# Optimization experiments

Measured on AMD Instinct MI355X. Metric: run time of the kernel, lower is better.

Reference implementation:

```python
import jax, jax.numpy as jnp
from jax import lax

D_MODEL = 1024
BATCH = 2
SEQ = 8192
DEPTH = 2
DEC_BATCH = 128
DEC_SEQ = 8
PAST_LEN = 8192

RWKV_HEAD = 64
RWKV_HEADS = D_MODEL // RWKV_HEAD
DECAY_LORA = 64
ICL_LORA = 64
GN_EPS = 64e-5
ATT_HEAD_DIM = 64
ATT_HEADS = D_MODEL // ATT_HEAD_DIM
ATT_KV_HEADS = 4
ATT_GROUP = ATT_HEADS // ATT_KV_HEADS
WINDOW = 128
BLOCK = WINDOW
ATT_SCALE = ATT_HEAD_DIM ** -0.5
NEG = -1e30
N_A = (DEPTH + 1) // 2
N_B = DEPTH // 2
ALPHA = (2 * DEPTH) ** 0.25
BETA = (8 * DEPTH) ** -0.25
LN_EPS = 1e-5


def layer_norm(x, g, b):
    xf = x.astype(jnp.float32)
    mu = jnp.mean(xf, -1, keepdims=True)
    var = jnp.mean(jnp.square(xf - mu), -1, keepdims=True)
    return ((xf - mu) * lax.rsqrt(var + LN_EPS) * g.astype(jnp.float32) + b.astype(jnp.float32)).astype(x.dtype)


def rwkv7_mixer(x, shift_prev, wkv0, mu, w_in, w0, w1, w2, a0, a1, a2, k_k, k_a, r_k, gn_g, gn_b, w_out):
    B, T, D = x.shape
    H, N = RWKV_HEADS, RWKV_HEAD
    f32 = jnp.float32
    x_prev = jnp.concatenate([shift_prev[:, None, :].astype(x.dtype), x[:, :-1]], axis=1)
    xx = x_prev - x
    xs = x[None] + xx[None] * mu[:, None, None, :]
    rkvg = jnp.einsum('pbtd,pde->pbte', xs[:4], w_in)
    r, k, v, g = rkvg[0], rkvg[1], rkvg[2], rkvg[3]
    wl = (w0 + jnp.tanh(xs[4] @ w1) @ w2).astype(f32)
    decay = jnp.exp(-jnp.exp(-jax.nn.softplus(-wl) - 0.5))
    a = jax.nn.sigmoid((a0 + (xs[5] @ a1) @ a2).astype(f32))
    heads = lambda t: t.reshape(B, T, H, N)
    kk = heads(k.astype(f32) * k_k.astype(f32))
    kk = kk / jnp.maximum(jnp.sqrt(jnp.sum(kk * kk, -1, keepdims=True)), 1e-12)
    kf = k.astype(f32) * (1.0 + (a - 1.0) * k_a.astype(f32))
    rh, kh, vh, ah, wh = heads(r.astype(f32)), heads(kf), heads(v.astype(f32)), heads(a), heads(decay)
    seq = (jnp.moveaxis(rh, 1, 0), jnp.moveaxis(wh, 1, 0), jnp.moveaxis(kh, 1, 0),
           jnp.moveaxis(vh, 1, 0), jnp.moveaxis(kk, 1, 0), jnp.moveaxis(kk * ah, 1, 0))

    def step(S, inp):
        r_t, w_t, k_t, v_t, kk_t, b_t = inp
        sa = jnp.einsum('bhvk,bhk->bhv', S, kk_t)
        S = S * w_t[:, :, None, :] - sa[..., None] * b_t[:, :, None, :] + v_t[..., None] * k_t[:, :, None, :]
        return S, jnp.einsum('bhvk,bhk->bhv', S, r_t)

    S_fin, ys = lax.scan(step, wkv0.astype(f32), seq)
    y = jnp.moveaxis(ys, 0, 1)
    m = jnp.mean(y, -1, keepdims=True)
    var = jnp.mean(jnp.square(y - m), -1, keepdims=True)
    y = (y - m) * lax.rsqrt(var + GN_EPS) * gn_g.astype(f32).reshape(H, N) + gn_b.astype(f32).reshape(H, N)
    y = y + jnp.sum(rh * kh * r_k.astype(f32), -1, keepdims=True) * vh
    out = (y.reshape(B, T, D).astype(x.dtype) * jax.nn.silu(g)) @ w_out
    return out, x[:, -1], S_fin.astype(x.dtype)


def swa_project(x, w_in):
    B, T, _ = x.shape
    HQ, HKV = ATT_HEADS * ATT_HEAD_DIM, ATT_KV_HEADS * ATT_HEAD_DIM
    z = x @ w_in
    q = z[..., :HQ].reshape(B, T, ATT_KV_HEADS, ATT_GROUP, ATT_HEAD_DIM)
    k = z[..., HQ:HQ + HKV].reshape(B, T, ATT_KV_HEADS, ATT_HEAD_DIM)
    v = z[..., HQ + HKV:HQ + 2 * HKV].reshape(B, T, ATT_KV_HEADS, ATT_HEAD_DIM)
    gate = z[..., HQ + 2 * HKV:]
    return q, k, v, gate


def alibi_slopes():
    h = jnp.arange(1, ATT_HEADS + 1, dtype=jnp.float32)
    return jnp.exp2(-8.0 * h / ATT_HEADS).reshape(ATT_KV_HEADS, ATT_GROUP)


def window_attend(q, k, v, q_pos, k_pos, sinks):
    s = jnp.einsum('bnqhgd,bnshd->bnhgqs', q, k, preferred_element_type=jnp.float32) * ATT_SCALE
    dist = q_pos[:, :, None] - k_pos[:, None, :]
    live = (dist >= 0) & (dist < WINDOW) & (k_pos[:, None, :] >= 0)
    s = s - alibi_slopes()[None, None, :, :, None, None] * dist.astype(jnp.float32)[None, :, None, None]
    s = jnp.where(live[None, :, None, None], s, NEG)
    sink = jnp.broadcast_to(sinks.astype(jnp.float32).reshape(ATT_KV_HEADS, ATT_GROUP)[None, None, :, :, None, None],
                            s.shape[:-1] + (1,))
    p = jax.nn.softmax(jnp.concatenate([s, sink], -1), axis=-1)[..., :-1]
    return jnp.einsum('bnhgqs,bnshd->bnqhgd', p.astype(v.dtype), v)


def swa_prompt(x, w_in, sinks, w_out):
    B, T, _ = x.shape
    nb = T // BLOCK
    q, k, v, gate = swa_project(x, w_in)
    qb = q.reshape(B, nb, BLOCK, ATT_KV_HEADS, ATT_GROUP, ATT_HEAD_DIM)
    kb = k.reshape(B, nb, BLOCK, ATT_KV_HEADS, ATT_HEAD_DIM)
    vb = v.reshape(B, nb, BLOCK, ATT_KV_HEADS, ATT_HEAD_DIM)
    band = lambda t: jnp.concatenate([jnp.concatenate([jnp.zeros_like(t[:, :1]), t[:, :-1]], 1), t], 2)
    pos = jnp.arange(T, dtype=jnp.int32).reshape(nb, BLOCK)
    k_pos = jnp.concatenate([pos - BLOCK, pos], 1)
    o = window_attend(qb, band(kb), band(vb), pos, k_pos, sinks).reshape(B, T, -1)
    out = (o * jax.nn.silu(gate)) @ w_out
    keep = min(WINDOW, T)
    return out, k[:, T - keep:], v[:, T - keep:]


def swa_sample(x, buf_k, buf_v, w_in, sinks, w_out):
    B, T, _ = x.shape
    wb = buf_k.shape[1]
    q, k, v, gate = swa_project(x, w_in)
    keys = jnp.concatenate([buf_k.astype(k.dtype), k], 1)
    vals = jnp.concatenate([buf_v.astype(v.dtype), v], 1)
    q_pos = PAST_LEN + jnp.arange(T, dtype=jnp.int32)
    k_pos = jnp.concatenate([PAST_LEN - wb + jnp.arange(wb, dtype=jnp.int32), q_pos])
    o = window_attend(q[:, None], keys[:, None], vals[:, None], q_pos[None], k_pos[None], sinks)[:, 0]
    out = (o.reshape(B, T, -1) * jax.nn.silu(gate)) @ w_out
    return out, keys[:, T:], vals[:, T:]


def setup_inputs(seed: int = 0) -> dict:
    key = jax.random.key(seed)
    ks = jax.random.split(key, 26)
    f32 = jnp.float32
    D, H, N = D_MODEL, RWKV_HEADS, RWKV_HEAD
    HQ, HKV = ATT_HEADS * ATT_HEAD_DIM, ATT_KV_HEADS * ATT_HEAD_DIM
    wb = min(WINDOW, PAST_LEN)
    nrm = lambda k, shape, s: s * jax.random.normal(k, shape, f32)
    att_cols = jnp.concatenate([jnp.ones((HQ + HKV,), f32), jnp.full((HKV,), BETA, f32), jnp.ones((HQ,), f32)])
    return {
        'x_prompt': nrm(ks[0], (BATCH, SEQ, D), 1.0),
        'x_sample': nrm(ks[1], (DEC_BATCH, DEC_SEQ, D), 1.0),
        'state_wkv': nrm(ks[2], (N_A, DEC_BATCH, H, N, N), 0.3),
        'state_shift': nrm(ks[3], (N_A, DEC_BATCH, D), 1.0),
        'cache_win_k': nrm(ks[4], (N_B, DEC_BATCH, wb, ATT_KV_HEADS, ATT_HEAD_DIM), 1.0),
        'cache_win_v': nrm(ks[5], (N_B, DEC_BATCH, wb, ATT_KV_HEADS, ATT_HEAD_DIM), 1.0),
        'ln_g': 1.0 + nrm(ks[6], (DEPTH, D), 0.05),
        'ln_b': nrm(ks[7], (DEPTH, D), 0.02),
        'rwkv_mu': jax.random.uniform(ks[8], (N_A, 6, D), f32),
        'rwkv_w_in': nrm(ks[9], (N_A, 4, D, D), D ** -0.5) * jnp.array([1.0, 1.0, BETA, 1.0], f32)[None, :, None, None],
        'rwkv_w0': jax.random.uniform(ks[10], (N_A, D), f32, -6.0, 1.0),
        'rwkv_w1': nrm(ks[11], (N_A, D, DECAY_LORA), D ** -0.5),
        'rwkv_w2': nrm(ks[12], (N_A, DECAY_LORA, D), 0.5 * DECAY_LORA ** -0.5),
        'rwkv_a0': nrm(ks[13], (N_A, D), 0.3),
        'rwkv_a1': nrm(ks[14], (N_A, D, ICL_LORA), D ** -0.5),
        'rwkv_a2': nrm(ks[15], (N_A, ICL_LORA, D), 0.5 * ICL_LORA ** -0.5),
        'rwkv_k_k': 0.85 + nrm(ks[16], (N_A, D), 0.05),
        'rwkv_k_a': 1.0 + nrm(ks[17], (N_A, D), 0.05),
        'rwkv_r_k': nrm(ks[18], (N_A, H, N), 0.1),
        'rwkv_gn_g': 1.0 + nrm(ks[19], (N_A, D), 0.05),
        'rwkv_gn_b': nrm(ks[20], (N_A, D), 0.02),
        'rwkv_w_out': nrm(ks[21], (N_A, D, D), BETA * D ** -0.5),
        'att_w_in': nrm(ks[22], (N_B, D, 2 * HQ + 2 * HKV), D ** -0.5) * att_cols,
        'att_sinks': nrm(ks[23], (N_B, ATT_HEADS), 1.0),
        'att_w_out': nrm(ks[24], (N_B, HQ, D), BETA * HQ ** -0.5),
    }


def reference(x_prompt, x_sample, state_wkv, state_shift, cache_win_k, cache_win_v, ln_g, ln_b,
              rwkv_mu, rwkv_w_in, rwkv_w0, rwkv_w1, rwkv_w2, rwkv_a0, rwkv_a1, rwkv_a2, rwkv_k_k,
              rwkv_k_a, rwkv_r_k, rwkv_gn_g, rwkv_gn_b, rwkv_w_out, att_w_in, att_sinks, att_w_out):
    xp, xs = x_prompt, x_sample
    bp = xp.shape[0]
    wkv_p, sh_p, wk_p, wv_p = [], [], [], []
    wkv_s, sh_s, wk_s, wv_s = [], [], [], []
    for i in range(DEPTH):
        j = i // 2
        if i % 2 == 0:
            prm = (rwkv_mu[j], rwkv_w_in[j], rwkv_w0[j], rwkv_w1[j], rwkv_w2[j], rwkv_a0[j], rwkv_a1[j],
                   rwkv_a2[j], rwkv_k_k[j], rwkv_k_a[j], rwkv_r_k[j], rwkv_gn_g[j], rwkv_gn_b[j], rwkv_w_out[j])
            zero_shift = jnp.zeros((bp, D_MODEL), xp.dtype)
            zero_wkv = jnp.zeros((bp, RWKV_HEADS, RWKV_HEAD, RWKV_HEAD), xp.dtype)
            dp, shp, Sp = rwkv7_mixer(xp, zero_shift, zero_wkv, *prm)
            ds, shs, Ss = rwkv7_mixer(xs, state_shift[j], state_wkv[j], *prm)
            wkv_p.append(Sp); sh_p.append(shp); wkv_s.append(Ss); sh_s.append(shs)
        else:
            dp, kp, vp = swa_prompt(xp, att_w_in[j], att_sinks[j], att_w_out[j])
            ds, ksn, vsn = swa_sample(xs, cache_win_k[j], cache_win_v[j], att_w_in[j], att_sinks[j], att_w_out[j])
            wk_p.append(kp); wv_p.append(vp); wk_s.append(ksn); wv_s.append(vsn)
        xp = layer_norm(ALPHA * xp + dp, ln_g[i], ln_b[i])
        xs = layer_norm(ALPHA * xs + ds, ln_g[i], ln_b[i])
    new_wkv_prompt = jnp.stack(wkv_p)
    new_shift_prompt = jnp.stack(sh_p)
    new_win_k_prompt = jnp.stack(wk_p)
    new_win_v_prompt = jnp.stack(wv_p)
    new_wkv_sample = jnp.stack(wkv_s)
    new_shift_sample = jnp.stack(sh_s)
    new_win_k_sample = jnp.stack(wk_s)
    new_win_v_sample = jnp.stack(wv_s)
    return (xp, xs, new_wkv_prompt, new_shift_prompt, new_win_k_prompt, new_win_v_prompt,
            new_wkv_sample, new_shift_sample, new_win_k_sample, new_win_v_sample)
```

## Files before the change

kernel.hip:

```cpp
#include <hip/hip_runtime.h>
#include <hip/hip_cooperative_groups.h>
#include <stdint.h>
#include <cstdio>
namespace cg = cooperative_groups;

#ifndef PHMASK
#define PHMASK 0xFFF
#endif
#ifndef PROBE
#define PROBE 0
#endif
#ifndef REPMASK
#define REPMASK 0
#endif
#ifndef MULTI_LAUNCH
#define MULTI_LAUNCH 0
#endif

typedef unsigned short bf16_t;
typedef _Float16 f16_t;
typedef __attribute__((ext_vector_type(8))) short bf16x8;
typedef __attribute__((ext_vector_type(4))) float f32x4;
typedef __attribute__((ext_vector_type(4))) unsigned u32x4;

#define DM 1024
#define NTOK 17408
#define NPR 16384
#define TP 8192
#define NC 32
#define CL 256
#define NBH 32
#define ALPHA_F 1.41421356237f
#define SMEM_BYTES (56 * 1024)
#define NPHASE 12

#define OUT_Y 0
#define OUT_WKV_P 17825792
#define OUT_SH_P 17956864
#define OUT_WK_P 17958912
#define OUT_WV_P 18024448
#define OUT_WKV_S 18089984
#define OUT_SH_S 26478592
#define OUT_WK_S 26609664
#define OUT_WV_S 30803968

struct Params {
  const float *x_prompt, *x_sample, *state_wkv, *state_shift, *cache_k, *cache_v, *ln_g, *ln_b;
  const float *mu, *w_in, *w0, *w1, *w2, *a0, *a1, *a2, *k_k, *k_a, *r_k, *gn_g, *gn_b, *w_out;
  const float *att_w_in, *att_sinks, *att_w_out;
  float* out;
  unsigned* bar;
  bf16_t *WtIn0, *W2t, *A2t, *WtOut0, *WtIn1, *WtOut1;
  bf16_t *XB, *XXB;
  bf16_t *Rb, *Kb, *Vb, *Gb;
  bf16_t *H1, *H2, *MU16;
  int phase_begin, phase_end;
};

typedef __bf16 hbf2 __attribute__((ext_vector_type(2)));
typedef float f32x2_ __attribute__((ext_vector_type(2)));
__device__ __forceinline__ unsigned pack2(float a, float b) {
  const f32x2_ v = {a, b};
  return __builtin_bit_cast(unsigned, __builtin_convertvector(v, hbf2));
}
__device__ __forceinline__ bf16_t f2bf(float f) { return (bf16_t)(pack2(f, 0.f) & 0xffffu); }
__device__ __forceinline__ float bf2f(bf16_t h) { return __uint_as_float(((unsigned)h) << 16); }
__device__ __forceinline__ float wave_sum(float x) {
#pragma unroll
  for (int o = 32; o >= 1; o >>= 1) x += __shfl_xor(x, o);
  return x;
}
__device__ __forceinline__ float wave_max(float x) {
#pragma unroll
  for (int o = 32; o >= 1; o >>= 1) x = fmaxf(x, __shfl_xor(x, o));
  return x;
}
__device__ __forceinline__ float quad_sum(float x) {
  x += __builtin_bit_cast(float, __builtin_amdgcn_update_dpp(0, __builtin_bit_cast(int, x), 0xB1, 0xF, 0xF, true));
  x += __builtin_bit_cast(float, __builtin_amdgcn_update_dpp(0, __builtin_bit_cast(int, x), 0x4E, 0xF, 0xF, true));
  return x;
}
__device__ __forceinline__ float sigmoidf_(float x) { return 1.f / (1.f + __expf(-x)); }
__device__ __forceinline__ const float* xin_row(const Params& P, int m) {
  return (m < NPR) ? (P.x_prompt + (size_t)m * DM) : (P.x_sample + (size_t)(m - NPR) * DM);
}

#define XB_TMO      128
#define XB_XCNT(j)  (256  + 64 * (j))
#define XB_XSUB(j)  (1280 + 64 * (j))
#define XB_XGEN(j)  (2304 + 64 * (j))
#define XB_TOP      3328
#define XB_TOPGEN   3392
#define XCD_BAR_WORDS 3456
#define XB_SPIN_CAP (1u << 22)
#define LAS __attribute__((address_space(3)))
__device__ __forceinline__ unsigned xb_ld(unsigned* p) { return __hip_atomic_load(p, __ATOMIC_RELAXED, __HIP_MEMORY_SCOPE_AGENT); }
__device__ __forceinline__ unsigned xb_add(unsigned* p, unsigned v) { return __hip_atomic_fetch_add(p, v, __ATOMIC_RELAXED, __HIP_MEMORY_SCOPE_AGENT); }
__device__ __forceinline__ unsigned xb_xcc_id() { return (unsigned)__builtin_amdgcn_s_getreg((3 << 11) | 20) & 0xFu; }
#define XB_SPIN(cond, bar) do { unsigned _sp = 0; while (cond) { __builtin_amdgcn_s_sleep(1); \
    if ((++_sp & 255u) == 0u) { if (xb_ld(&(bar)[XB_TMO])) break; if (_sp > XB_SPIN_CAP) { atomicAdd(&(bar)[XB_TMO], 1u); break; } } } } while (0)
struct XcdBarrier { unsigned* bar; unsigned x; volatile LAS unsigned* st; };
__device__ __forceinline__ XcdBarrier xcd_barrier_post(unsigned* bar, volatile LAS unsigned* st) {
  XcdBarrier b; b.bar = bar; b.x = xb_xcc_id(); b.st = st;
  if (threadIdx.x == 0) (void)xb_add(&bar[XB_XCNT(b.x)], 1u);
  return b;
}
__device__ __forceinline__ void xcd_barrier_complete(unsigned* bar, unsigned x, unsigned& nloc, unsigned& nx) {
  const unsigned G = gridDim.x * gridDim.y * gridDim.z;
  unsigned sum, cnt, mine, sp = 0u;
  for (;;) {
    sum = 0u; cnt = 0u; mine = 0u;
#pragma unroll
    for (unsigned j = 0; j < 16; ++j) { const unsigned c = xb_ld(&bar[XB_XCNT(j)]); sum += c; cnt += (c > 0u) ? 1u : 0u; mine = (j == x) ? c : mine; }
    if (sum == G) break;
    __builtin_amdgcn_s_sleep(1);
    if ((++sp & 255u) == 0u) { if (xb_ld(&bar[XB_TMO])) break; if (sp > XB_SPIN_CAP) { atomicAdd(&bar[XB_TMO], 1u); break; } }
// ... 7 lines not shown
    unsigned* bar = b.bar;
    __builtin_amdgcn_s_waitcnt(0);
    unsigned nloc = b.st[0], nx = b.st[1];
    if (nloc == 0u) { xcd_barrier_complete(bar, b.x, nloc, nx); b.st[0] = nloc; b.st[1] = nx; }
    const unsigned old = xb_add(&bar[XB_XSUB(b.x)], 1u);
    const unsigned gen = old / nloc;
    if (old + 1u == (gen + 1u) * nloc) {
      __builtin_amdgcn_fence(__ATOMIC_RELEASE, "agent");
      asm volatile("s_waitcnt vmcnt(0)" ::: "memory");
      const unsigned og = xb_add(&bar[XB_TOP], 1u);
      const unsigned tg = og / nx;
      if (og + 1u == (tg + 1u) * nx) xb_add(&bar[XB_TOPGEN], 1u);
      else XB_SPIN(xb_ld(&bar[XB_TOPGEN]) == tg, bar);
      __builtin_amdgcn_fence(__ATOMIC_ACQUIRE, "agent");
      xb_add(&bar[XB_XGEN(b.x)], 1u);
      asm volatile("s_waitcnt vmcnt(0)" ::: "memory");
    } else {
      XB_SPIN(xb_ld(&bar[XB_XGEN(b.x)]) == gen, bar);
      __builtin_amdgcn_fence(__ATOMIC_ACQUIRE, "agent");
      asm volatile("s_waitcnt vmcnt(0)" ::: "memory");
    }
  }
  __syncthreads();
}

__device__ __forceinline__ unsigned short f2h_bits(float f) { const _Float16 h = (_Float16)f; return __builtin_bit_cast(unsigned short, h); }
__device__ __forceinline__ unsigned pack2h(float a, float b) { return (unsigned)f2h_bits(a) | ((unsigned)f2h_bits(b) << 16); }
__device__ __forceinline__ void transpose_tile(const float* __restrict__ src, int ld, int k0, int n0, bf16_t* __restrict__ dst, int ldd, float* tile, bool half = false) {
  const int t = threadIdx.x;
  {
    const int n = t & 63, kq = t >> 6;
#pragma unroll 4
    for (int i = 0; i < 16; i++) { const int k = i * 4 + kq; tile[k * 65 + n] = src[(size_t)(k0 + k) * ld + n0 + n]; }
  }
  __syncthreads();
  {
    const int k = t & 63, nq = t >> 6;
#pragma unroll 4
    for (int i = 0; i < 16; i++) { const int n2 = i * 4 + nq; const float v_ = tile[k * 65 + n2]; dst[(size_t)(n0 + n2) * ldd + k0 + k] = half ? f2h_bits(v_) : f2bf(v_); }
  }
  __syncthreads();
}

__device__ __forceinline__ void phase_prep(const Params& P, unsigned char* smem, int bid, int nb) {
  float* tile = (float*)smem;
  const int t = threadIdx.x;
  const int NITEMS = 2242 + 4352 + 130;
  for (int id = bid; id < NITEMS; id += nb) {
    if (id < 1024) { const int p = id >> 8, r = id & 255; transpose_tile(P.w_in + (size_t)p * DM * DM, DM, (r >> 4) * 64, (r & 15) * 64, P.WtIn0 + (size_t)p * DM * DM, DM, tile, true); }
    else if (id < 1040) transpose_tile(P.w1, 64, (id - 1024) * 64, 0, P.WtIn0 + (size_t)4096 * DM, DM, tile, true);
    else if (id < 1056) transpose_tile(P.a1, 64, (id - 1040) * 64, 0, P.WtIn0 + (size_t)4224 * DM, DM, tile, true);
    else if (id < 1072) transpose_tile(P.w2, DM, 0, (id - 1056) * 64, P.W2t, 64, tile);
    else if (id < 1088) transpose_tile(P.a2, DM, 0, (id - 1072) * 64, P.A2t, 64, tile);
    else if (id < 1344) { const int r = id - 1088; transpose_tile(P.w_out, DM, (r >> 4) * 64, (r & 15) * 64, P.WtOut0, DM, tile); }
    else if (id < 1984) { const int r = id - 1344; transpose_tile(P.att_w_in, 2560, (r / 40) * 64, (r % 40) * 64, P.WtIn1, DM, tile); }
    else if (id < 2240) { const int r = id - 1984; transpose_tile(P.att_w_out, DM, (r >> 4) * 64, (r & 15) * 64, P.WtOut1, DM, tile); }
    else if (id < 2242) {
      uint4* z = (uint4*)(P.WtIn0 + (size_t)(id == 2240 ? 4160 : 4288) * DM);
      for (int i = t; i < 8192; i += 256) z[i] = make_uint4(0, 0, 0, 0);
      if (id == 2240) for (int i = t; i < 6 * DM; i += 256) P.MU16[i] = f2h_bits(P.mu[i]);
    } else if (id < 2242 + 4352) {
      const int it = id - 2242;
#pragma unroll
      for (int q = 0; q < 4; q++) {
        const int m = it * 4 + q;
        const float4 x = ((const float4*)xin_row(P, m))[t];
        float4 pv = make_float4(0.f, 0.f, 0.f, 0.f);
        if (m < NPR) { if ((m & (TP - 1)) != 0) pv = ((const float4*)xin_row(P, m - 1))[t]; }
        else { const int ms = m - NPR; if ((ms & 7) != 0) pv = ((const float4*)xin_row(P, m - 1))[t]; else pv = ((const float4*)(P.state_shift + (size_t)(ms >> 3) * DM))[t]; }
        uint2 xb, xxb;
        xb.x = pack2h(x.x, x.y); xb.y = pack2h(x.z, x.w);
        xxb.x = pack2h(pv.x - x.x, pv.y - x.y); xxb.y = pack2h(pv.z - x.z, pv.w - x.w);
        ((uint2*)(P.XB + (size_t)m * DM))[t] = xb;
        ((uint2*)(P.XXB + (size_t)m * DM))[t] = xxb;
      }
    } else {
      const int r = id - (2242 + 4352);
      if (r < 2) ((float4*)(P.out + OUT_SH_P + (size_t)r * DM))[t] = ((const float4*)(P.x_prompt + ((size_t)r * TP + TP - 1) * DM))[t];
      else { const int b = r - 2; ((float4*)(P.out + OUT_SH_S + (size_t)b * DM))[t] = ((const float4*)(P.x_sample + ((size_t)b * 8 + 7) * DM))[t]; }
    }
  }
}

#define LDB 40
typedef _Float16 f16x8 __attribute__((ext_vector_type(8)));
typedef _Float16 f16x2 __attribute__((ext_vector_type(2)));
__device__ __forceinline__ unsigned xs16(unsigned x, unsigned d, unsigned m) {
  const f16x2 r = __builtin_elementwise_fma(__builtin_bit_cast(f16x2, d), __builtin_bit_cast(f16x2, m), __builtin_bit_cast(f16x2, x));
  return __builtin_bit_cast(unsigned, r);
}
template <int MODE>
__device__ __forceinline__ void gemm_tile(const Params& P, unsigned char* smem, int mt, int nt) {
  constexpr int KT = (MODE == 2) ? 1 : 16;
  bf16_t* Asb[2]; bf16_t* Bsb[2];
  Asb[0] = (bf16_t*)smem; Bsb[0] = Asb[0] + 128 * LDB; Asb[1] = Bsb[0] + 128 * LDB; Bsb[1] = Asb[1] + 128 * LDB;
  const int t = threadIdx.x, lane = t & 63, w = t >> 6;
  const int wm = w >> 1, wn = w & 1;
  const int g = lane >> 4, lc = lane & 15;
  const int lr = t >> 2, lc4 = t & 3;
  const int m0 = mt * 128, n0 = nt * 128;

  const bf16_t* Ap; const bf16_t* A2p = nullptr; const bf16_t* mup = nullptr; const bf16_t* Bp; int lda, ldb;
  if (MODE == 1) {
    const int p = (nt < 32) ? (nt >> 3) : (4 + (nt - 32));
    Ap = P.XB; A2p = P.XXB; lda = DM; mup = P.MU16 + (size_t)p * DM;
    Bp = P.WtIn0 + (size_t)((nt < 32) ? n0 : (4096 + (nt - 32) * 128)) * DM; ldb = DM;
  } else if (MODE == 2) {
    Ap = (nt < 8) ? P.H1 : P.H2; lda = 64;
    Bp = ((nt < 8) ? P.W2t : P.A2t) + (size_t)((nt & 7) * 128) * 64; ldb = 64;
  } else if (MODE == 3) { Ap = P.Gb; lda = DM; Bp = P.WtOut0 + (size_t)n0 * DM; ldb = DM; }
  else if (MODE == 4 || MODE == 6) { Ap = P.Rb; lda = DM; Bp = P.WtIn1 + (size_t)n0 * DM; ldb = DM; }
  else { Ap = P.Gb; lda = DM; Bp = P.WtOut1 + (size_t)n0 * DM; ldb = DM; }

  f32x4 acc[4][4];
#pragma unroll
  for (int i = 0; i < 4; i++)
#pragma unroll
    for (int j = 0; j < 4; j++) acc[i][j] = (f32x4){0.f, 0.f, 0.f, 0.f};

  u32x4 ra[2][2][2], rb[2][2][2], ra2[2][2][2], rmu[2][2];
  const unsigned voffA = (unsigned)(lr * lda + lc4 * 8) * 2u;
  const unsigned voffB = (unsigned)(lr * ldb + lc4 * 8) * 2u;
  const char* baseA = (const char*)(Ap + (size_t)m0 * lda);
  const char* baseA2 = (const char*)(A2p + (size_t)m0 * lda);
  const char* baseB = (const char*)Bp;
#define LOADH(S_, kt_, H_) do { if ((kt_) < KT) { \
    _Pragma("unroll") for (int ii_ = 0; ii_ < 2; ii_++) { \
      const size_t uo_ = ((size_t)(64 * ii_) * lda + (size_t)(kt_) * 64 + 32 * (H_)) * 2; \
      const size_t uob_ = ((size_t)(64 * ii_) * ldb + (size_t)(kt_) * 64 + 32 * (H_)) * 2; \
      ra[S_][H_][ii_] = *(const u32x4*)(baseA + uo_ + voffA); \
      if (MODE == 1) ra2[S_][H_][ii_] = *(const u32x4*)(baseA2 + uo_ + voffA); \
      rb[S_][H_][ii_] = *(const u32x4*)(baseB + uob_ + voffB); \
    } \
    if (MODE == 1) rmu[S_][H_] = *(const u32x4*)(mup + (kt_) * 64 + 32 * (H_) + lc4 * 8); \
  } } while (0)
#define STOREH(S_, H_, B_) do { \
    _Pragma("unroll") for (int ii_ = 0; ii_ < 2; ii_++) { \
      const int row_ = lr + 64 * ii_; \
      u32x4 av_ = ra[S_][H_][ii_]; \
      if (MODE == 1) { \
        const u32x4 xv_ = ra[S_][H_][ii_], dv_ = ra2[S_][H_][ii_], mv_ = rmu[S_][H_]; \
        av_ = (u32x4){xs16(xv_.x, dv_.x, mv_.x), xs16(xv_.y, dv_.y, mv_.y), xs16(xv_.z, dv_.z, mv_.z), xs16(xv_.w, dv_.w, mv_.w)}; \
      } \
      *(u32x4*)(Asb[B_] + row_ * LDB + lc4 * 8) = av_; \
      *(u32x4*)(Bsb[B_] + row_ * LDB + lc4 * 8) = rb[S_][H_][ii_]; \
    } \
  } while (0)
#define COMPUTE_SUB(B_) do { if (!(MODE == 6 && PROBE == 3)) { \
    bf16x8 af[4], bfr[4]; \
    _Pragma("unroll") for (int i = 0; i < 4; i++) af[i] = *(const bf16x8*)(Bsb[B_] + (wn * 64 + i * 16 + lc) * LDB + g * 8); \
    _Pragma("unroll") for (int j = 0; j < 4; j++) bfr[j] = *(const bf16x8*)(Asb[B_] + (wm * 64 + j * 16 + lc) * LDB + g * 8); \
    _Pragma("unroll") for (int i = 0; i < 4; i++) \
      _Pragma("unroll") for (int j = 0; j < 4; j++) { \
        if (MODE == 1) acc[i][j] = __builtin_amdgcn_mfma_f32_16x16x32_f16(__builtin_bit_cast(f16x8, af[i]), __builtin_bit_cast(f16x8, bfr[j]), acc[i][j], 0, 0, 0); \
        else acc[i][j] = __builtin_amdgcn_mfma_f32_16x16x32_bf16(af[i], bfr[j], acc[i][j], 0, 0, 0); \
      } \
  } } while (0)
  __syncthreads();
  LOADH(0, 0, 0); LOADH(0, 0, 1); LOADH(1, 1, 0); LOADH(1, 1, 1);
  STOREH(0, 0, 0);
  LOADH(0, 2, 0);
  __syncthreads();
  for (int kt = 0; kt < KT; kt += 2) {
    STOREH(0, 1, 1); LOADH(0, kt + 2, 1);
    COMPUTE_SUB(0);
    __syncthreads();
    if (kt + 1 < KT) { STOREH(1, 0, 0); LOADH(1, kt + 3, 0); }
    COMPUTE_SUB(1);
    __syncthreads();
    if (kt + 1 < KT) {
      STOREH(1, 1, 1); LOADH(1, kt + 3, 1);
      COMPUTE_SUB(0);
      __syncthreads();
      if (kt + 2 < KT) { STOREH(0, 0, 0); LOADH(0, kt + 4, 0); }
      COMPUTE_SUB(1);
      __syncthreads();
    }
  }
#pragma unroll
  for (int i = 0; i < 4; i++) {
    const int nl = wn * 64 + i * 16 + 4 * g;
#pragma unroll
    for (int j = 0; j < 4; j++) {
      const int m = m0 + wm * 64 + j * 16 + lc;
      const f32x4 v = acc[i][j];
      if (MODE == 1) {
        if (nt < 32) {
          const int p = nt >> 3, c = (nt & 7) * 128 + nl;
          bf16_t* dst = (p == 0) ? P.Rb : (p == 1) ? P.Kb : (p == 2) ? P.Vb : P.Gb;
          uint2 o; o.x = pack2(v[0], v[1]); o.y = pack2(v[2], v[3]);
          *(uint2*)(dst + (size_t)m * DM + c) = o;
        } else if (nl < 64) {
          uint2 o;
          if (nt == 32) { o.x = pack2(tanhf(v[0]), tanhf(v[1])); o.y = pack2(tanhf(v[2]), tanhf(v[3])); *(uint2*)(P.H1 + (size_t)m * 64 + nl) = o; }
          else { o.x = pack2(v[0], v[1]); o.y = pack2(v[2], v[3]); *(uint2*)(P.H2 + (size_t)m * 64 + nl) = o; }
        }
      } else if (MODE == 2) {
        const int c = (nt & 7) * 128 + nl;
        f16_t o[4];
        if (nt < 8) {
          const float4 w0v = *(const float4*)(P.w0 + c);
          const float ws[4] = {w0v.x, w0v.y, w0v.z, w0v.w};
#pragma unroll
          for (int r = 0; r < 4; r++) o[r] = (f16_t)(sigmoidf_(ws[r] + v[r]) * 0.60653065971f);
          *(uint2*)((f16_t*)P.XB + (size_t)m * DM + c) = *(uint2*)o;
        } else {
          const float4 a0v = *(const float4*)(P.a0 + c);
          const float as_[4] = {a0v.x, a0v.y, a0v.z, a0v.w};
#pragma unroll
          for (int r = 0; r < 4; r++) o[r] = (f16_t)sigmoidf_(as_[r] + v[r]);
          *(uint2*)((f16_t*)P.XXB + (size_t)m * DM + c) = *(uint2*)o;
        }
      } else if (MODE == 3 || MODE == 5) {
        const int c = n0 + nl;
        float4 res;
        if (MODE == 3) res = *(const float4*)(xin_row(P, m) + c);
        else res = *(const float4*)(P.out + OUT_Y + (size_t)m * DM + c);
        float4 o = make_float4(v[0] + ALPHA_F * res.x, v[1] + ALPHA_F * res.y, v[2] + ALPHA_F * res.z, v[3] + ALPHA_F * res.w);
        *(float4*)(P.out + OUT_Y + (size_t)m * DM + c) = o;
      } else if (MODE == 6) {
        uint2 o; o.x = pack2(v[0], v[1]); o.y = pack2(v[2], v[3]);
        *(uint2*)(P.XB + (size_t)(m & 4095) * DM + ((n0 + nl) & 1023)) = o;
      } else if (MODE == 4) {
        uint2 o; o.x = pack2(v[0], v[1]); o.y = pack2(v[2], v[3]);
        if (nt < 8) { *(uint2*)(P.Kb + (size_t)m * DM + n0 + nl) = o; }
        else if (nt >= 12) { *(uint2*)(P.Vb + (size_t)m * DM + (nt - 12) * 128 + nl) = o; }
        else {
          const bool isk = nt < 10;
          const int ck = (nt & 1) * 128 + nl;
          bf16_t* K1 = P.XB; bf16_t* V1 = P.XB + (size_t)NTOK * 256; bf16_t* VT1 = P.XB + (size_t)NTOK * 512;
          *(uint2*)((isk ? K1 : V1) + (size_t)m * 256 + ck) = o;
          const float4 fo = make_float4(v[0], v[1], v[2], v[3]);
          if (m < NPR) {
            const int b = m >> 13, tt = m & (TP - 1);
            if (!isk) {
              const int hk = ck >> 6, d = ck & 63;
              bf16_t* vt = VT1 + ((size_t)((b * 4 + hk) * 64 + d)) * TP + tt;
              vt[0] = f2bf(v[0]); vt[TP] = f2bf(v[1]); vt[2 * TP] = f2bf(v[2]); vt[3 * TP] = f2bf(v[3]);
            }
            if (tt >= TP - 128) *(float4*)(P.out + (isk ? OUT_WK_P : OUT_WV_P) + ((size_t)(b * 128 + tt - (TP - 128))) * 256 + ck) = fo;
          } else {
            const int ms = m - NPR, b = ms >> 3, tt = ms & 7;
            *(float4*)(P.out + (isk ? OUT_WK_S : OUT_WV_S) + ((size_t)(b * 128 + 120 + tt)) * 256 + ck) = fo;
          }
        }
      }
    }
  }
}
template <int MODE>
__device__ __forceinline__ void gemm_phase(const Params& P, unsigned char* smem, int bid, int nb) {
  constexpr int NT = (MODE == 1) ? 34 : (MODE == 2) ? 16 : (MODE == 4 || MODE == 6) ? 20 : 8;
  const int ntiles = 136 * NT;
  for (int tile = bid; tile < ntiles; tile += nb) gemm_tile<MODE>(P, smem, tile % 136, tile / 136);
}

// ... 291 lines not shown
    for (int dm = 0; dm < 4; dm++) { O[dm][0] = (f32x4){0.f, 0.f, 0.f, 0.f}; O[dm][1] = (f32x4){0.f, 0.f, 0.f, 0.f}; }
    for (int kt = 0; kt < 3; kt++) {
      if (n == 0 && (qh + kt) < 2) continue;
      f32x4 S[4][2];
#pragma unroll
      for (int mm = 0; mm < 4; mm++) { S[mm][0] = (f32x4){0.f, 0.f, 0.f, 0.f}; S[mm][1] = (f32x4){0.f, 0.f, 0.f, 0.f}; }
#pragma unroll
      for (int ks = 0; ks < 2; ks++)
#pragma unroll
        for (int mm = 0; mm < 4; mm++) {
          const bf16x8 kf = *(const bf16x8*)(Ks + (kt * 64 + mm * 16 + lc) * 72 + ks * 32 + g * 8);
          S[mm][0] = __builtin_amdgcn_mfma_f32_16x16x32_bf16(kf, qf[0][ks], S[mm][0], 0, 0, 0);
          S[mm][1] = __builtin_amdgcn_mfma_f32_16x16x32_bf16(kf, qf[1][ks], S[mm][1], 0, 0, 0);
        }
#pragma unroll
      for (int nn = 0; nn < 2; nn++) {
        const int qi = i0 + 16 * nn + lc;
        float mx = mrun[nn];
#pragma unroll
        for (int mm = 0; mm < 4; mm++)
#pragma unroll
          for (int r = 0; r < 4; r++) {
            const int j = 64 * (qh + kt) + 16 * mm + 4 * g + r;
            const int dist = 128 + qi - j;
            const bool live = (dist >= 0) && (dist < 128);
            const float sv = live ? (S[mm][nn][r] * 0.125f - slope * (float)dist) : -1e30f;
            S[mm][nn][r] = sv; mx = fmaxf(mx, sv);
          }
        mx = fmaxf(mx, __shfl_xor(mx, 16)); mx = fmaxf(mx, __shfl_xor(mx, 32));
        const float corr = __expf(mrun[nn] - mx); mrun[nn] = mx;
        float sum = 0.f;
#pragma unroll
        for (int mm = 0; mm < 4; mm++)
#pragma unroll
          for (int r = 0; r < 4; r++) { const float pp = __expf(S[mm][nn][r] - mx); S[mm][nn][r] = pp; sum += pp; }
        sum += __shfl_xor(sum, 16); sum += __shfl_xor(sum, 32);
        lrun[nn] = lrun[nn] * corr + sum;
#pragma unroll
        for (int dm = 0; dm < 4; dm++) { O[dm][nn][0] *= corr; O[dm][nn][1] *= corr; O[dm][nn][2] *= corr; O[dm][nn][3] *= corr; }
      }
#pragma unroll
      for (int k2 = 0; k2 < 2; k2++) {
        bf16x8 pf[2];
#pragma unroll
        for (int nn = 0; nn < 2; nn++) {
          const unsigned u0 = pack2(S[2 * k2][nn][0], S[2 * k2][nn][1]), u1 = pack2(S[2 * k2][nn][2], S[2 * k2][nn][3]);
          const unsigned u2 = pack2(S[2 * k2 + 1][nn][0], S[2 * k2 + 1][nn][1]), u3 = pack2(S[2 * k2 + 1][nn][2], S[2 * k2 + 1][nn][3]);
          const uint4 uu = make_uint4(u0, u1, u2, u3);
          pf[nn] = *(const bf16x8*)&uu;
        }
#pragma unroll
        for (int dm = 0; dm < 4; dm++) {
          const bf16_t* vb = Vs + (dm * 16 + lc) * 200 + kt * 64 + k2 * 32 + 4 * g;
          const uint2 lo = *(const uint2*)vb, hi = *(const uint2*)(vb + 16);
          const uint4 uu = make_uint4(lo.x, lo.y, hi.x, hi.y);
          const bf16x8 vf = *(const bf16x8*)&uu;
          O[dm][0] = __builtin_amdgcn_mfma_f32_16x16x32_bf16(vf, pf[0], O[dm][0], 0, 0, 0);
          O[dm][1] = __builtin_amdgcn_mfma_f32_16x16x32_bf16(vf, pf[1], O[dm][1], 0, 0, 0);
        }
      }
    }
#pragma unroll
    for (int nn = 0; nn < 2; nn++) {
      const float inv = 1.f / lrun[nn];
      const size_t tok = (size_t)(tokb + 16 * nn + lc);
#pragma unroll
      for (int dm = 0; dm < 4; dm++) {
        const int d = dm * 16 + 4 * g;
        const uint2 gv = *(const uint2*)(G1 + tok * DM + h * 64 + d);
        const float g0 = __uint_as_float(gv.x << 16), g1 = __uint_as_float(gv.x & 0xffff0000u);
        const float g2 = __uint_as_float(gv.y << 16), g3 = __uint_as_float(gv.y & 0xffff0000u);
        uint2 o;
        o.x = pack2(O[dm][nn][0] * inv * g0 * sigmoidf_(g0), O[dm][nn][1] * inv * g1 * sigmoidf_(g1));
        o.y = pack2(O[dm][nn][2] * inv * g2 * sigmoidf_(g2), O[dm][nn][3] * inv * g3 * sigmoidf_(g3));
        *(uint2*)(AO + tok * DM + h * 64 + d) = o;
      }
    }
  }
}

__device__ __forceinline__ void attn_sample_item(const Params& P, unsigned char* smem, int item) {
  const int b = item >> 2, hk = item & 3;
  const int t = threadIdx.x, lane = t & 63, w = t >> 6;
  float* qs = (float*)smem + w * 512;
  float* ps = (float*)smem + 2048 + w * (8 * 136);
  const bf16_t* K1 = P.XB; const bf16_t* V1 = P.XB + (size_t)NTOK * 256;
  const bf16_t* Q1 = P.Kb; const bf16_t* G1 = P.Vb; bf16_t* AO = P.Gb;
  const int h = hk * 4 + w;
  const float slope = exp2f(-0.5f * (float)(h + 1));
  const float sink = P.att_sinks[h];
  const int tok0 = NPR + b * 8;
  __syncthreads();
  for (int idx = t; idx < 120 * 16; idx += 256) {
    const int row = idx >> 4, c4 = idx & 15;
    const size_t so = ((size_t)(b * 128 + row + 8)) * 256 + hk * 64 + c4 * 4;
    const size_t dofs = ((size_t)(b * 128 + row)) * 256 + hk * 64 + c4 * 4;
    *(float4*)(P.out + OUT_WK_S + dofs) = *(const float4*)(P.cache_k + so);
    *(float4*)(P.out + OUT_WV_S + dofs) = *(const float4*)(P.cache_v + so);
  }
#pragma unroll
  for (int i = 0; i < 8; i++) qs[i * 64 + lane] = bf2f(Q1[(size_t)(tok0 + i) * DM + h * 64 + lane]);
  __builtin_amdgcn_wave_barrier();
  asm volatile("s_waitcnt lgkmcnt(0)" ::: "memory");
  float sc[3][8];
#pragma unroll
  for (int ksel = 0; ksel < 3; ksel++) {
    float acc[8];
#pragma unroll
    for (int i = 0; i < 8; i++) acc[i] = 0.f;
    const float* kp = P.cache_k + ((size_t)(b * 128 + lane + 64 * (ksel & 1))) * 256 + hk * 64;
    const bf16_t* kpb = K1 + (size_t)(tok0 + (lane & 7)) * 256 + hk * 64;
#pragma unroll 2
    for (int d4 = 0; d4 < 16; d4++) {
      float4 kv;
      if (ksel < 2) kv = ((const float4*)kp)[d4];
      else { const uint2 u = ((const uint2*)kpb)[d4]; kv = make_float4(__uint_as_float(u.x << 16), __uint_as_float(u.x & 0xffff0000u), __uint_as_float(u.y << 16), __uint_as_float(u.y & 0xffff0000u)); }
#pragma unroll
      for (int i = 0; i < 8; i++) {
        const float4 qv = *(const float4*)(qs + i * 64 + 4 * d4);
        acc[i] = fmaf(qv.x, kv.x, acc[i]); acc[i] = fmaf(qv.y, kv.y, acc[i]); acc[i] = fmaf(qv.z, kv.z, acc[i]); acc[i] = fmaf(qv.w, kv.w, acc[i]);
      }
    }
#pragma unroll
    for (int i = 0; i < 8; i++) {
      int dist; bool live;
      if (ksel < 2) { const int j = lane + 64 * ksel; dist = 128 + i - j; live = (j > i); }
      else { dist = i - lane; live = (lane <= i); }
      sc[ksel][i] = live ? (acc[i] * 0.125f - slope * (float)dist) : -1e30f;
    }
  }
#pragma unroll
  for (int i = 0; i < 8; i++) {
    float mx = fmaxf(fmaxf(sc[0][i], sc[1][i]), sc[2][i]);
    mx = fmaxf(wave_max(mx), sink);
    const float p0 = __expf(sc[0][i] - mx), p1 = __expf(sc[1][i] - mx), p2 = __expf(sc[2][i] - mx);
    const float den = wave_sum(p0 + p1 + p2) + __expf(sink - mx);
    const float inv = 1.f / den;
    ps[i * 136 + lane] = p0 * inv; ps[i * 136 + 64 + lane] = p1 * inv;
    if (lane < 8) ps[i * 136 + 128 + lane] = p2 * inv;
  }
  __builtin_amdgcn_wave_barrier();
  asm volatile("s_waitcnt lgkmcnt(0)" ::: "memory");
  float o[8];
#pragma unroll
  for (int i = 0; i < 8; i++) o[i] = 0.f;
  for (int j = 0; j < 136; j++) {
    float v;
    if (j < 128) v = P.cache_v[((size_t)(b * 128 + j)) * 256 + hk * 64 + lane];
    else v = bf2f(V1[(size_t)(tok0 + j - 128) * 256 + hk * 64 + lane]);
#pragma unroll
    for (int i = 0; i < 8; i++) o[i] = fmaf(ps[i * 136 + j], v, o[i]);
  }
#pragma unroll
  for (int i = 0; i < 8; i++) {
    const size_t off = (size_t)(tok0 + i) * DM + h * 64 + lane;
    const float gt = bf2f(G1[off]);
    AO[off] = f2bf(o[i] * gt * sigmoidf_(gt));
  }
}
__device__ __forceinline__ void phase_attn(const Params& P, unsigned char* smem, int bid, int nb) {
  for (int item = bid; item < 1024 + 512; item += nb) {
    if (item < 1024) attn_prompt_item(P, smem, item);
    else attn_sample_item(P, smem, item - 1024);
  }
}

#if MULTI_LAUNCH
#define PH_BARRIER(ph)
#else
#define PH_BARRIER(ph) do { if ((ph) + 1 < P.phase_end) xcd_barrier(xb); } while (0)
#endif
#define RUN_PH(ph, call) do { if (P.phase_begin <= (ph) && (ph) < P.phase_end) { if ((REPMASK >> (ph)) & 1) { call; PH_BARRIER(ph); } call; PH_BARRIER(ph); } } while (0)

__global__ void __launch_bounds__(256, 2) fwd_kernel(Params P) {
  __shared__ __attribute__((aligned(16))) unsigned char smem[SMEM_BYTES];
  const int bid = blockIdx.x, nb = gridDim.x;
#if !MULTI_LAUNCH
  __shared__ uint4 xb_words;
  if (threadIdx.x == 0) xb_words = make_uint4(0u, 0u, 0u, 0u);
  __syncthreads();
  XcdBarrier xb = xcd_barrier_post(P.bar, (volatile LAS unsigned*)&xb_words);
#endif
#if (PHMASK >> 0) & 1
  RUN_PH(0, phase_prep(P, smem, bid, nb));
#endif
#if (PHMASK >> 1) & 1
  RUN_PH(1, gemm_phase<1>(P, smem, bid, nb));
#endif
#if (PHMASK >> 2) & 1
  RUN_PH(2, gemm_phase<2>(P, smem, bid, nb));
#endif
#if (PHMASK >> 3) & 1
  RUN_PH(3, phase_scan1(P, smem, bid, nb));
#endif
#if (PHMASK >> 4) & 1
  RUN_PH(4, phase_scan2(P, smem, bid, nb));
#endif
#if (PHMASK >> 5) & 1
  RUN_PH(5, phase_scan3(P, smem, bid, nb));
#endif
#if (PHMASK >> 6) & 1
  RUN_PH(6, gemm_phase<3>(P, smem, bid, nb));
#endif
#if (PHMASK >> 7) & 1
  RUN_PH(7, phase_ln(P, 0, bid, nb));
#endif
#if (PHMASK >> 8) & 1
  RUN_PH(8, gemm_phase<4>(P, smem, bid, nb));
#endif
#if (PHMASK >> 9) & 1
  RUN_PH(9, phase_attn(P, smem, bid, nb));
#endif
#if (PHMASK >> 10) & 1
  RUN_PH(10, gemm_phase<5>(P, smem, bid, nb));
#endif
#if (PHMASK >> 11) & 1
  RUN_PH(11, phase_ln(P, 1, bid, nb));
#endif
#if PROBE
  xcd_barrier(xb);
  gemm_phase<6>(P, smem, bid, nb);
#endif
#if !MULTI_LAUNCH
  if (P.phase_end > NPHASE) cg::this_grid().sync();
#endif
}

extern "C" void kernel_launch(void* const* d_in, const int* in_sizes, int n_in, void* d_out, int out_size, void* d_ws, size_t ws_size, hipStream_t stream) {
  Params P{};
  P.x_prompt = (const float*)d_in[0]; P.x_sample = (const float*)d_in[1]; P.state_wkv = (const float*)d_in[2]; P.state_shift = (const float*)d_in[3];
  P.cache_k = (const float*)d_in[4]; P.cache_v = (const float*)d_in[5]; P.ln_g = (const float*)d_in[6]; P.ln_b = (const float*)d_in[7];
  P.mu = (const float*)d_in[8]; P.w_in = (const float*)d_in[9]; P.w0 = (const float*)d_in[10]; P.w1 = (const float*)d_in[11]; P.w2 = (const float*)d_in[12];
  P.a0 = (const float*)d_in[13]; P.a1 = (const float*)d_in[14]; P.a2 = (const float*)d_in[15]; P.k_k = (const float*)d_in[16]; P.k_a = (const float*)d_in[17];
  P.r_k = (const float*)d_in[18]; P.gn_g = (const float*)d_in[19]; P.gn_b = (const float*)d_in[20]; P.w_out = (const float*)d_in[21];
  P.att_w_in = (const float*)d_in[22]; P.att_sinks = (const float*)d_in[23]; P.att_w_out = (const float*)d_in[24];
  P.out = (float*)d_out;
  unsigned char* ws = (unsigned char*)d_ws;
  size_t off = 0;
  auto take = [&](size_t bytes) { unsigned char* p = ws + off; off += (bytes + 255) & ~(size_t)255; return p; };
  P.bar = (unsigned*)take(16384);
  P.WtIn0 = (bf16_t*)take((size_t)4352 * DM * 2);
  P.W2t = (bf16_t*)take((size_t)DM * 64 * 2);
  P.A2t = (bf16_t*)take((size_t)DM * 64 * 2);
  P.WtOut0 = (bf16_t*)take((size_t)DM * DM * 2);
  P.WtIn1 = (bf16_t*)take((size_t)2560 * DM * 2);
  P.WtOut1 = (bf16_t*)take((size_t)DM * DM * 2);
  P.XB = (bf16_t*)take((size_t)NTOK * DM * 2);
  P.XXB = (bf16_t*)take((size_t)NTOK * DM * 2);
  P.Rb = (bf16_t*)take((size_t)NTOK * DM * 2);
  P.Kb = (bf16_t*)take((size_t)NTOK * DM * 2);
  P.Vb = (bf16_t*)take((size_t)NTOK * DM * 2);
  P.Gb = (bf16_t*)take((size_t)NTOK * DM * 2);
  P.H1 = (bf16_t*)take((size_t)NTOK * 64 * 2);
  P.H2 = (bf16_t*)take((size_t)NTOK * 64 * 2);
  P.MU16 = (bf16_t*)take((size_t)6 * DM * 2);
  if (off > ws_size) { fprintf(stderr, "workspace too small: need %zu have %zu\n", off, ws_size); return; }
#if MULTI_LAUNCH
  for (int ph = 0; ph < NPHASE; ph++) {
    P.phase_begin = ph; P.phase_end = ph + 1;
    hipLaunchKernelGGL(fwd_kernel, dim3(512), dim3(256), 0, stream, P);
  }
#else
  static int grid_blocks = 0;
  if (!grid_blocks) {
    int dev = 0, cus = 0, per_cu = 0;
    hipGetDevice(&dev);
    hipDeviceGetAttribute(&cus, hipDeviceAttributeMultiprocessorCount, dev);
    hipOccupancyMaxActiveBlocksPerMultiprocessor(&per_cu, fwd_kernel, 256, 0);
    if (per_cu > 2) per_cu = 2;
    if (per_cu < 1) per_cu = 1;
    grid_blocks = cus * per_cu;
  }
  hipMemsetAsync(P.bar, 0, 16384, stream);
  P.phase_begin = 0; P.phase_end = NPHASE;
  void* args[] = {&P};
  hipError_t e = hipLaunchCooperativeKernel((void*)fwd_kernel, dim3(grid_blocks), dim3(256), args, 0, stream);
  if (e != hipSuccess) fprintf(stderr, "cooperative launch failed: %s (grid %d)\n", hipGetErrorString(e), grid_blocks);
#endif
}
```

Before: 1.648 ms.

## Stage sample-attention K/V windows in shared memory and pad GEMM LDS stride

The decode-attention item now cooperatively loads the 136-row K window (padded to stride 65) and later the V window into LDS, so each wave reads K/V from shared memory instead of every wave re-reading the cached fp32 rows from global memory. The cache-shift copy to the output window is fused into the K/V load loop. The GEMM LDS row stride also goes from 40 to 48 and the shared buffer grows to 61 KB, which may lower occupancy at two blocks per CU. Probe-only hooks are added for timing the attention parts separately.

```diff
diff --git a/kernel.hip b/kernel.hip
--- a/kernel.hip
+++ b/kernel.hip
@@ -31,7 +31,7 @@
 #define CL 256
 #define NBH 32
 #define ALPHA_F 1.41421356237f
-#define SMEM_BYTES (56 * 1024)
+#define SMEM_BYTES (61 * 1024)
 #define NPHASE 12
 
 #define OUT_Y 0
@@ -205,7 +205,7 @@
   }
 }
 
-#define LDB 40
+#define LDB 48
 typedef _Float16 f16x8 __attribute__((ext_vector_type(8)));
 typedef _Float16 f16x2 __attribute__((ext_vector_type(2)));
 __device__ __forceinline__ unsigned xs16(unsigned x, unsigned d, unsigned m) {
@@ -287,14 +287,14 @@
   for (int kt = 0; kt < KT; kt += 2) {
     STOREH(0, 1, 1); LOADH(0, kt + 2, 1);
     COMPUTE_SUB(0);
-    __syncthreads();
+    if (!(MODE == 6 && PROBE == 5)) __syncthreads();
     if (kt + 1 < KT) { STOREH(1, 0, 0); LOADH(1, kt + 3, 0); }
     COMPUTE_SUB(1);
     __syncthreads();
     if (kt + 1 < KT) {
       STOREH(1, 1, 1); LOADH(1, kt + 3, 1);
       COMPUTE_SUB(0);
-      __syncthreads();
+      if (!(MODE == 6 && PROBE == 5)) __syncthreads();
       if (kt + 2 < KT) { STOREH(0, 0, 0); LOADH(0, kt + 4, 0); }
       COMPUTE_SUB(1);
       __syncthreads();
@@ -752,8 +752,9 @@
 __device__ __forceinline__ void attn_sample_item(const Params& P, unsigned char* smem, int item) {
   const int b = item >> 2, hk = item & 3;
   const int t = threadIdx.x, lane = t & 63, w = t >> 6;
-  float* qs = (float*)smem + w * 512;
-  float* ps = (float*)smem + 2048 + w * (8 * 136);
+  float* kv = (float*)smem;
+  float* qs = kv + 136 * 65 + w * 512;
+  float* ps = kv + 136 * 65 + 2048 + w * (8 * 136);
   const bf16_t* K1 = P.XB; const bf16_t* V1 = P.XB + (size_t)NTOK * 256;
   const bf16_t* Q1 = P.Kb; const bf16_t* G1 = P.Vb; bf16_t* AO = P.Gb;
   const int h = hk * 4 + w;
@@ -761,34 +762,42 @@
   const float sink = P.att_sinks[h];
   const int tok0 = NPR + b * 8;
   __syncthreads();
-  for (int idx = t; idx < 120 * 16; idx += 256) {
-    const int row = idx >> 4, c4 = idx & 15;
-    const size_t so = ((size_t)(b * 128 + row + 8)) * 256 + hk * 64 + c4 * 4;
-    const size_t dofs = ((size_t)(b * 128 + row)) * 256 + hk * 64 + c4 * 4;
-    *(float4*)(P.out + OUT_WK_S + dofs) = *(const float4*)(P.cache_k + so);
-    *(float4*)(P.out + OUT_WV_S + dofs) = *(const float4*)(P.cache_v + so);
+#pragma unroll 2
+  for (int it = 0; it < 8; it++) {
+    const int idx = t + 256 * it; const int row = idx >> 4, c4 = idx & 15;
+    const size_t so = ((size_t)(b * 128 + row)) * 256 + hk * 64 + c4 * 4;
+    const float4 kx = *(const float4*)(P.cache_k + so);
+    const float4 vx = *(const float4*)(P.cache_v + so);
+    float* kd = kv + row * 65 + c4 * 4;
+    kd[0] = kx.x; kd[1] = kx.y; kd[2] = kx.z; kd[3] = kx.w;
+    if (row >= 8) {
+      const size_t dofs = ((size_t)(b * 128 + row - 8)) * 256 + hk * 64 + c4 * 4;
+      *(float4*)(P.out + OUT_WK_S + dofs) = kx;
+      *(float4*)(P.out + OUT_WV_S + dofs) = vx;
+    }
+  }
+#pragma unroll
+  for (int it = 0; it < 2; it++) {
+    const int idx = t + 256 * it; const int r8 = idx >> 6, d = idx & 63;
+    kv[(128 + r8) * 65 + d] = bf2f(K1[(size_t)(tok0 + r8) * 256 + hk * 64 + d]);
   }
 #pragma unroll
   for (int i = 0; i < 8; i++) qs[i * 64 + lane] = bf2f(Q1[(size_t)(tok0 + i) * DM + h * 64 + lane]);
-  __builtin_amdgcn_wave_barrier();
-  asm volatile("s_waitcnt lgkmcnt(0)" ::: "memory");
+  __syncthreads();
   float sc[3][8];
 #pragma unroll
   for (int ksel = 0; ksel < 3; ksel++) {
     float acc[8];
 #pragma unroll
     for (int i = 0; i < 8; i++) acc[i] = 0.f;
-    const float* kp = P.cache_k + ((size_t)(b * 128 + lane + 64 * (ksel & 1))) * 256 + hk * 64;
-    const bf16_t* kpb = K1 + (size_t)(tok0 + (lane & 7)) * 256 + hk * 64;
+    const float* kr = kv + ((ksel < 2) ? (lane + 64 * ksel) : (128 + (lane & 7))) * 65;
 #pragma unroll 2
     for (int d4 = 0; d4 < 16; d4++) {
-      float4 kv;
-      if (ksel < 2) kv = ((const float4*)kp)[d4];
-      else { const uint2 u = ((const uint2*)kpb)[d4]; kv = make_float4(__uint_as_float(u.x << 16), __uint_as_float(u.x & 0xffff0000u), __uint_as_float(u.y << 16), __uint_as_float(u.y & 0xffff0000u)); }
+      const float k0 = kr[4 * d4], k1 = kr[4 * d4 + 1], k2 = kr[4 * d4 + 2], k3 = kr[4 * d4 + 3];
 #pragma unroll
       for (int i = 0; i < 8; i++) {
         const float4 qv = *(const float4*)(qs + i * 64 + 4 * d4);
-        acc[i] = fmaf(qv.x, kv.x, acc[i]); acc[i] = fmaf(qv.y, kv.y, acc[i]); acc[i] = fmaf(qv.z, kv.z, acc[i]); acc[i] = fmaf(qv.w, kv.w, acc[i]);
+        acc[i] = fmaf(qv.x, k0, acc[i]); acc[i] = fmaf(qv.y, k1, acc[i]); acc[i] = fmaf(qv.z, k2, acc[i]); acc[i] = fmaf(qv.w, k3, acc[i]);
       }
     }
 #pragma unroll
@@ -809,17 +818,29 @@
     ps[i * 136 + lane] = p0 * inv; ps[i * 136 + 64 + lane] = p1 * inv;
     if (lane < 8) ps[i * 136 + 128 + lane] = p2 * inv;
   }
-  __builtin_amdgcn_wave_barrier();
-  asm volatile("s_waitcnt lgkmcnt(0)" ::: "memory");
+  __syncthreads();
+#pragma unroll 4
+  for (int it = 0; it < 8; it++) {
+    const int idx = t + 256 * it; const int row = idx >> 4, c4 = idx & 15;
+    *(float4*)(kv + row * 64 + c4 * 4) = *(const float4*)(P.cache_v + ((size_t)(b * 128 + row)) * 256 + hk * 64 + c4 * 4);
+  }
+#pragma unroll
+  for (int it = 0; it < 2; it++) {
+    const int idx = t + 256 * it; const int r8 = idx >> 6, d = idx & 63;
+    kv[(128 + r8) * 64 + d] = bf2f(V1[(size_t)(tok0 + r8) * 256 + hk * 64 + d]);
+  }
+  __syncthreads();
   float o[8];
 #pragma unroll
   for (int i = 0; i < 8; i++) o[i] = 0.f;
-  for (int j = 0; j < 136; j++) {
-    float v;
-    if (j < 128) v = P.cache_v[((size_t)(b * 128 + j)) * 256 + hk * 64 + lane];
-    else v = bf2f(V1[(size_t)(tok0 + j - 128) * 256 + hk * 64 + lane]);
-#pragma unroll
-    for (int i = 0; i < 8; i++) o[i] = fmaf(ps[i * 136 + j], v, o[i]);
+#pragma unroll 2
+  for (int j0 = 0; j0 < 136; j0 += 4) {
+    const float v0 = kv[(j0) * 64 + lane], v1 = kv[(j0 + 1) * 64 + lane], v2 = kv[(j0 + 2) * 64 + lane], v3 = kv[(j0 + 3) * 64 + lane];
+#pragma unroll
+    for (int i = 0; i < 8; i++) {
+      const float4 pa = *(const float4*)(ps + i * 136 + j0);
+      o[i] = fmaf(pa.x, v0, o[i]); o[i] = fmaf(pa.y, v1, o[i]); o[i] = fmaf(pa.z, v2, o[i]); o[i] = fmaf(pa.w, v3, o[i]);
+    }
   }
 #pragma unroll
   for (int i = 0; i < 8; i++) {
@@ -829,6 +850,11 @@
   }
 }
 __device__ __forceinline__ void phase_attn(const Params& P, unsigned char* smem, int bid, int nb) {
+#if PROBE == 7
+  for (int item = bid; item < 1024; item += nb) attn_prompt_item(P, smem, item);
+#elif PROBE == 8
+  for (int item = bid; item < 512; item += nb) attn_sample_item(P, smem, item);
+#endif
   for (int item = bid; item < 1024 + 512; item += nb) {
     if (item < 1024) attn_prompt_item(P, smem, item);
     else attn_sample_item(P, smem, item - 1024);
@@ -887,7 +913,7 @@
 #if (PHMASK >> 11) & 1
   RUN_PH(11, phase_ln(P, 1, bid, nb));
 #endif
-#if PROBE
+#if PROBE && PROBE < 7
   xcd_barrier(xb);
   gemm_phase<6>(P, smem, bid, nb);
 #endif
```

New measurement: 1.632 ms. About the same (-1.0%).
